# Kernel tuning notes

Hardware: AMD Instinct MI355X
Metric: run time of the kernel (lower is better)

Reference implementation:

```python
import jax
import jax.numpy as jnp
from jax import lax

D_MODEL = 1024
BATCH = 8
SEQ = 4096
DEPTH = 2

GRID_W = 64
CTX_LEN = 256
NORM_EPS = 1e-6
N_MOD = 6

POOL_WINDOWS = (2, 4, 8, 16)
POOL_WIDTH = D_MODEL // 4
POOL_GROUP = POOL_WIDTH // len(POOL_WINDOWS)

MLA_HEADS = 8
MLA_NOPE = 64
MLA_ROPE = 32
MLA_V = 64
MLA_Q_RANK = 384
MLA_KV_RANK = 256
MLA_WIDTH = MLA_HEADS * MLA_V
Q_BLOCK = 128
ROPE_BASE = 10000.0

RWKV_HEAD = 64
RWKV_WIDTH = D_MODEL // 4
RWKV_HEADS = RWKV_WIDTH // RWKV_HEAD
DECAY_RANK = 64
AAA_RANK = 64
GATE_RANK = 128
RWKV_GN_EPS = 64e-5
RWKV_SIZES = (RWKV_WIDTH, RWKV_WIDTH, RWKV_WIDTH, DECAY_RANK, DECAY_RANK, AAA_RANK, AAA_RANK, GATE_RANK)
RWKV_IN = 3 * RWKV_WIDTH + 2 * DECAY_RANK + 2 * AAA_RANK + GATE_RANK

N_BRANCH = 3
IN_SIZES = (POOL_WIDTH, MLA_Q_RANK, MLA_KV_RANK, MLA_ROPE, RWKV_IN, N_BRANCH * D_MODEL)
IN_COLS = POOL_WIDTH + MLA_Q_RANK + MLA_KV_RANK + MLA_ROPE + RWKV_IN + N_BRANCH * D_MODEL
D_FF = 4 * D_MODEL


def split_cols(z, sizes):
    idx = []
    acc = 0
    for s in sizes[:-1]:
        acc += s
        idx.append(acc)
    return jnp.split(z, idx, axis=-1)


def rms_norm(x, g, eps=NORM_EPS):
    xf = x.astype(jnp.float32)
    y = xf * lax.rsqrt(jnp.mean(xf * xf, axis=-1, keepdims=True) + eps)
    return (y * g).astype(x.dtype)


def modulate(h, shift, scale):
    return h * (1.0 + scale) + shift


def axial_rope_tables(n_tokens):
    rows = n_tokens // GRID_W
    row = jnp.repeat(jnp.arange(rows), GRID_W).astype(jnp.float32)
    col = jnp.tile(jnp.arange(GRID_W), rows).astype(jnp.float32)
    n_freq = MLA_ROPE // 4
    inv_freq = jnp.power(ROPE_BASE, -jnp.arange(n_freq, dtype=jnp.float32) / n_freq)
    ang = jnp.concatenate([row[:, None] * inv_freq, col[:, None] * inv_freq], axis=-1)
    return jnp.cos(ang), jnp.sin(ang)


def apply_rope(x, cos, sin):
    half = MLA_ROPE // 2
    cos = cos.astype(x.dtype)
    sin = sin.astype(x.dtype)
    x1, x2 = x[..., :half], x[..., half:]
    return jnp.concatenate([x1 * cos - x2 * sin, x1 * sin + x2 * cos], axis=-1)


def pool_mixer(u, pool_w, pool_scale):
    B, L, _ = u.shape
    uf = u.astype(jnp.float32)
    csum = jnp.concatenate([jnp.zeros((B, 1, POOL_WIDTH), jnp.float32), jnp.cumsum(uf, axis=1)], axis=1)
    t = jnp.arange(L)
    groups = []
    for gi, win in enumerate(POOL_WINDOWS):
        sl = slice(gi * POOL_GROUP, (gi + 1) * POOL_GROUP)
        lo = jnp.clip(t - win // 2, 0, L)
        hi = jnp.clip(t + win // 2, 0, L)
        total = jnp.take(csum[..., sl], hi, axis=1) - jnp.take(csum[..., sl], lo, axis=1)
        mean = total / (hi - lo).astype(jnp.float32)[:, None]
        groups.append(mean - uf[..., sl])
    pooled = jnp.stack(groups, axis=2).astype(u.dtype)
    y = jnp.einsum('blgc,gcd->blgd', pooled, pool_w).reshape(B, L, POOL_WIDTH)
    return y * pool_scale


def mla_queries(q_c, p):
    B, L, _ = q_c.shape
    q = (rms_norm(q_c, p['mla_q_norm']) @ p['mla_w_uq']).reshape(B, L, MLA_HEADS, MLA_NOPE + MLA_ROPE)
    q_nope = rms_norm(q[..., :MLA_NOPE], p['qk_gain_q'][:MLA_NOPE])
    q_rope = rms_norm(q[..., MLA_NOPE:], p['qk_gain_q'][MLA_NOPE:])
    return q_nope, q_rope


def mla_keys(kv_c, k_r, p):
    B, L, _ = kv_c.shape
    kv = (rms_norm(kv_c, p['mla_kv_norm']) @ p['mla_w_ukv']).reshape(B, L, MLA_HEADS, MLA_NOPE + MLA_V)
    k_nope = rms_norm(kv[..., :MLA_NOPE], p['qk_gain_k'][:MLA_NOPE])
    v = kv[..., MLA_NOPE:]
    k_rope = rms_norm(k_r, p['qk_gain_k'][MLA_NOPE:])
    return k_nope, k_rope, v


def attend(qn, qr, kn, kr, v):
    s = jnp.einsum('bqhd,bkhd->bhqk', qn, kn) + jnp.einsum('bqhd,bkd->bhqk', qr, kr)
    s = s.astype(jnp.float32) * ((MLA_NOPE + MLA_ROPE) ** -0.5)
    prob = jax.nn.softmax(s, axis=-1)
    return jnp.einsum('bhqk,bkhd->bqhd', prob.astype(v.dtype), v)


def latent_attention(qn, qr, kn, kr, v):
    B, L, H, _ = qn.shape
    nb = L // Q_BLOCK

    def blocks(a):
        return jnp.moveaxis(a.reshape((B, nb, Q_BLOCK) + a.shape[2:]), 1, 0)

    out = lax.map(lambda q: attend(q[0], q[1], kn, kr, v), (blocks(qn), blocks(qr)))
    return jnp.moveaxis(out, 0, 1).reshape(B, L, H * MLA_V)


def bidir_shift(z, mu_prev, mu_next):
    zp = jnp.pad(z, ((0, 0), (1, 0), (0, 0)))[:, :-1]
    zn = jnp.pad(z, ((0, 0), (0, 1), (0, 0)))[:, 1:]
    return z + mu_prev * (zp - z) + mu_next * (zn - z)


def rwkv_prepare(z, p):
    B, L, _ = z.shape
    z = bidir_shift(z.astype(jnp.float32), p['rwkv_mu'][0], p['rwkv_mu'][1])
    r, k, v, wd_f, wd_b, ad_f, ad_b, gd = split_cols(z, RWKV_SIZES)

    def heads(t):
        return t.reshape(B, L, RWKV_HEADS, RWKV_HEAD).astype(jnp.float32)

    kk = heads(k * p['rwkv_kk'])
    kk = kk * lax.rsqrt(jnp.maximum(jnp.sum(kk * kk, axis=-1, keepdims=True), 1e-24))
    dirs = []
    for d, (wd, ad) in enumerate(((wd_f, ad_f), (wd_b, ad_b))):
        w_log = -jax.nn.softplus(-(p['rwkv_w0'][d] + jnp.tanh(wd) @ p['rwkv_w2'][d])) - 0.5
        decay = jnp.exp(-jnp.exp(w_log.astype(jnp.float32)))
        a = jax.nn.sigmoid(p['rwkv_a0'][d] + ad @ p['rwkv_a2'][d])
        k_d = k * (1.0 + (a - 1.0) * p['rwkv_ka'][d])
        a_h = heads(a)
        dirs.append((heads(decay), heads(k_d), -kk, kk * a_h))
    return heads(r), heads(v), gd, dirs


def rwkv7_scan(s0, r, decay, k, a_vec, b_vec, v, reverse, emit):
    def step(S, inp):
        r_t, w_t, k_t, a_t, b_t, v_t = inp
        sa = jnp.einsum('bhvk,bhk->bhv', S, a_t)
        S = S * w_t[:, :, None, :] + sa[..., None] * b_t[:, :, None, :] + v_t[..., None] * k_t[:, :, None, :]
        y = jnp.einsum('bhvk,bhk->bhv', S, r_t) if emit else None
        return S, y

    xs = tuple(jnp.moveaxis(t, 1, 0) for t in (r, decay, k, a_vec, b_vec, v))
    S, ys = lax.scan(step, s0, xs, reverse=reverse)
    return S, (jnp.moveaxis(ys, 0, 1) if emit else None)


def rwkv_readout(y, r, v, k_f, k_b, gd, p):
    B, L = y.shape[:2]
    mu = jnp.mean(y, axis=-1, keepdims=True)
    var = jnp.mean(jnp.square(y - mu), axis=-1, keepdims=True)
    yn = ((y - mu) * lax.rsqrt(var + RWKV_GN_EPS)).reshape(B, L, RWKV_WIDTH) * p['rwkv_ln_w'] + p['rwkv_ln_b']
    bonus = jnp.sum(r * (0.5 * (k_f + k_b)) * p['rwkv_rk'], axis=-1, keepdims=True) * v
    g = jax.nn.sigmoid(gd) @ p['rwkv_g2']
    return (yn + bonus.reshape(B, L, RWKV_WIDTH)) * g


def merge_branches(o_pool, o_mla, o_rwkv, gate_cols, p):
    g_pool, g_mla, g_rwkv = jnp.split(jax.nn.sigmoid(gate_cols), N_BRANCH, axis=-1)
    m = (g_pool * (o_pool @ p['w_br_pool'])
         + g_mla * (o_mla @ p['w_br_mla'])
         + g_rwkv * (o_rwkv @ p['w_br_rwkv']))
    return m @ p['w_o']


def mixer_sublayer(h_l, h_c, p, cos, sin, need_ctx):
    B, L, _ = h_l.shape
    Lc = h_c.shape[1]
    pool_l, qc_l, kvc_l, kr_l, rw_l, gate_l = split_cols(h_l @ p['w_in'], IN_SIZES)
    pool_c, qc_c, kvc_c, kr_c, rw_c, gate_c = split_cols(h_c @ p['w_in'], IN_SIZES)

    o_pool_l = pool_mixer(pool_l, p['pool_w'], p['pool_scale'])

    kn_c, krn_c, v_c = mla_keys(kvc_c, kr_c, p)
    kn_l, krn_l, v_l = mla_keys(kvc_l, kr_l, p)
    krn_l = apply_rope(krn_l, cos, sin)
    qn_l, qr_l = mla_queries(qc_l, p)
    qr_l = apply_rope(qr_l, cos[:, None, :], sin[:, None, :])
    o_mla_l = latent_attention(qn_l, qr_l,
                               jnp.concatenate([kn_l, kn_c], axis=1),
                               jnp.concatenate([krn_l, krn_c], axis=1),
                               jnp.concatenate([v_l, v_c], axis=1))

    r_c, vr_c, gd_c, dirs_c = rwkv_prepare(rw_c, p)
    r_l, vr_l, gd_l, dirs_l = rwkv_prepare(rw_l, p)
    s0 = jnp.zeros((B, RWKV_HEADS, RWKV_HEAD, RWKV_HEAD), jnp.float32)
    ys_l = []
    ys_c = []
    for d in range(2):
        rev = d == 1
        s_ctx, yc = rwkv7_scan(s0, r_c, *dirs_c[d], vr_c, rev, need_ctx)
        _, yl = rwkv7_scan(s_ctx, r_l, *dirs_l[d], vr_l, rev, True)
        ys_l.append(yl)
        ys_c.append(yc)
    o_rwkv_l = rwkv_readout(ys_l[0] + ys_l[1], r_l, vr_l, dirs_l[0][1], dirs_l[1][1], gd_l, p)

    out_l = merge_branches(o_pool_l, o_mla_l, o_rwkv_l, gate_l, p)
    if not need_ctx:
        return out_l, None

    o_pool_c = pool_mixer(pool_c, p['pool_w'], p['pool_scale'])
    qn_c, qr_c = mla_queries(qc_c, p)
    o_mla_c = attend(qn_c, qr_c, kn_c, krn_c, v_c).reshape(B, Lc, MLA_WIDTH)
    o_rwkv_c = rwkv_readout(ys_c[0] + ys_c[1], r_c, vr_c, dirs_c[0][1], dirs_c[1][1], gd_c, p)
    out_c = merge_branches(o_pool_c, o_mla_c, o_rwkv_c, gate_c, p)
    return out_l, out_c


def sq_relu_mlp(h, w1, w2):
    return jnp.square(jax.nn.relu(h @ w1)) @ w2


def setup_inputs(seed: int = 0) -> dict:
    key = jax.random.key(seed)
    keys = iter(jax.random.split(key, 48))

    def nrm(shape, scale):
        return scale * jax.random.normal(next(keys), shape, jnp.float32)

    D = D_MODEL
    return {
        'x': nrm((BATCH, SEQ, D), 1.0),
        'c': nrm((BATCH, D), 1.0),
# ... rest of the reference not shown
```

## Files before the change

kernel.hip:

```cpp
#include <hip/hip_runtime.h>
#include <hip/hip_cooperative_groups.h>
#include <stdint.h>
#include <cstdio>
namespace cg = cooperative_groups;

typedef unsigned short u16;
typedef __attribute__((ext_vector_type(8))) short bf16x8;
typedef __attribute__((ext_vector_type(4))) float f32x4;
typedef __attribute__((ext_vector_type(16))) float f32x16;
typedef __bf16 bf16x2_t __attribute__((ext_vector_type(2)));
typedef float float2_t __attribute__((ext_vector_type(2)));

#define DI __device__ __forceinline__

constexpr int D = 1024, NB = 8, L = 4096, LC = 256, LK = 4352;
constexpr int NTL = NB * L;
constexpr int NTC = NB * LC;
constexpr int NT = NTL + NTC;
constexpr int INC = 5152;
constexpr int ZA = 928;
constexpr int ZR = 1152;
constexpr int DFF = 4096;

constexpr size_t al256(size_t x) { return (x + 255) / 256 * 256; }
// ... 7 lines not shown
constexpr size_t OFF_RSKV = OFF_RSQ + al256(NT * 4);
constexpr size_t OFF_CTX = OFF_RSKV + al256(NT * 4);
constexpr size_t OFF_W = OFF_CTX + (size_t)NTC * D * 4;
constexpr size_t WO_WIN = 0;
constexpr size_t WO_UQ = WO_WIN + (size_t)INC * 1024 * 2;
constexpr size_t WO_UKV = WO_UQ + (size_t)768 * 384 * 2;
constexpr size_t WO_BRP = WO_UKV + (size_t)1024 * 256 * 2;
constexpr size_t WO_BRM = WO_BRP + (size_t)1024 * 256 * 2;
constexpr size_t WO_BRR = WO_BRM + (size_t)1024 * 512 * 2;
constexpr size_t WO_WO = WO_BRR + (size_t)1024 * 256 * 2;
constexpr size_t WO_W1 = WO_WO + (size_t)1024 * 1024 * 2;
constexpr size_t WO_W2 = WO_W1 + (size_t)4096 * 1024 * 2;
constexpr size_t WO_RW2 = WO_W2 + (size_t)1024 * 4096 * 2;
constexpr size_t WO_RA2 = WO_RW2 + (size_t)2 * 256 * 64 * 2;
constexpr size_t WO_RG2 = WO_RA2 + (size_t)2 * 256 * 64 * 2;
constexpr size_t W_LAYER = al256(WO_RG2 + (size_t)256 * 128 * 2);
constexpr size_t OFF_R1 = OFF_W + 2 * W_LAYER;
constexpr size_t SZ_Q = (size_t)NB * 8 * LK * 96 * 2;
constexpr size_t SZ_VT = (size_t)NB * 8 * 64 * LK * 2;
constexpr size_t SZ_R1 = 2 * SZ_Q + SZ_VT;
constexpr size_t OFF_R2 = OFF_R1 + al256(SZ_R1);
constexpr size_t SZ_TOK256 = (size_t)NT * 256 * 2;
constexpr size_t OFF_R3 = OFF_R2 + al256((size_t)NT * ZA * 2);
constexpr size_t OFF_R4 = OFF_R3 + 10 * SZ_TOK256;
constexpr size_t OFF_KR = OFF_R4 + SZ_TOK256;
constexpr size_t OFF_OMLA = OFF_KR + al256((size_t)NT * 32 * 2);
constexpr size_t WS_END = OFF_OMLA + (size_t)NT * 512 * 2;
static_assert(WS_END <= 536870912ull, "workspace map exceeds 4x the largest tensor");
constexpr size_t OFF_HB1 = OFF_R3;
constexpr size_t OFF_HBG = OFF_R1 + (size_t)NT * 1024 * 2;
constexpr size_t OFF_HB2 = OFF_R3 + 5 * SZ_TOK256;
enum { SA_R = 0, SA_V = 1, SA_KDF = 2, SA_KDB = 3, SA_G = 4, SA_KKN = 5, SA_OMWF = 6, SA_BF = 7, SA_OMWB = 8, SA_BB = 9 };

struct Params { const float* in[34]; float* out; char* ws; };

enum { I_X = 0, I_C, I_CTX, I_CCTX, I_N1G, I_N2G, I_WADA, I_BADA, I_WIN, I_POOLW, I_POOLS, I_QNORM, I_WUQ, I_KVNORM, I_WUKV,
       I_GQ, I_GK, I_MU, I_W0, I_W2R, I_A0, I_A2R, I_KA, I_KK, I_RK, I_G2R, I_LNW, I_LNB, I_BRP, I_BRM, I_BRR, I_WO, I_W1, I_W2 };

DI float bf2f(u16 h) { return __uint_as_float(((unsigned)h) << 16); }
DI float bflo(unsigned u) { return __uint_as_float(u << 16); }
DI float bfhi(unsigned u) { return __uint_as_float(u & 0xffff0000u); }
DI unsigned pack2(float a, float b) { float2_t v = {a, b}; bf16x2_t r = __builtin_convertvector(v, bf16x2_t); return __builtin_bit_cast(unsigned, r); }
DI u16 f2bf(float a) { return (u16)(pack2(a, 0.f) & 0xffffu); }
DI float sigmoidf_(float x) { return 1.f / (1.f + __expf(-x)); }
DI float siluf_(float x) { return x / (1.f + __expf(-x)); }
DI float rowsum16(float x) {
  x += __builtin_bit_cast(float, __builtin_amdgcn_update_dpp(0, __builtin_bit_cast(int, x), 0x128, 0xf, 0xf, false));
  x += __builtin_bit_cast(float, __builtin_amdgcn_update_dpp(0, __builtin_bit_cast(int, x), 0x124, 0xf, 0xf, false));
  x += __builtin_bit_cast(float, __builtin_amdgcn_update_dpp(0, __builtin_bit_cast(int, x), 0x122, 0xf, 0xf, false));
  x += __builtin_bit_cast(float, __builtin_amdgcn_update_dpp(0, __builtin_bit_cast(int, x), 0x121, 0xf, 0xf, false));
  return x;
}
DI float wavesum(float x) {
  for (int o = 32; o > 0; o >>= 1) x += __shfl_xor(x, o, 64);
  return x;
}
DI void grid_barrier(unsigned* ctr, unsigned& epoch) {
  asm volatile("s_waitcnt vmcnt(0)" ::: "memory");
  __syncthreads();
  epoch++;
  if (threadIdx.x == 0) {
    __builtin_amdgcn_fence(__ATOMIC_RELEASE, "agent");
    asm volatile("s_waitcnt vmcnt(0)" ::: "memory");
    const unsigned target = epoch * gridDim.x;
    __hip_atomic_fetch_add(ctr, 1u, __ATOMIC_RELAXED, __HIP_MEMORY_SCOPE_AGENT);
    while (__hip_atomic_load(ctr, __ATOMIC_RELAXED, __HIP_MEMORY_SCOPE_AGENT) < target) __builtin_amdgcn_s_sleep(2);
    __builtin_amdgcn_fence(__ATOMIC_ACQUIRE, "agent");
    asm volatile("s_waitcnt vmcnt(0)" ::: "memory");
  }
  __syncthreads();
}


#define XB_TMO      128
#define XB_XCNT(j)  (256  + 64 * (j))
#define XB_XSUB(j)  (1280 + 64 * (j))
#define XB_XGEN(j)  (2304 + 64 * (j))
#define XB_TOP      3328
#define XB_TOPGEN   3392
#define XB_SPIN_CAP (1u << 22)
#define LAS __attribute__((address_space(3)))
DI unsigned xb_ld(unsigned* p)              { return __hip_atomic_load(p, __ATOMIC_RELAXED, __HIP_MEMORY_SCOPE_AGENT); }
DI unsigned xb_add(unsigned* p, unsigned v) { return __hip_atomic_fetch_add(p, v, __ATOMIC_RELAXED, __HIP_MEMORY_SCOPE_AGENT); }
DI unsigned xb_xcc_id() { return (unsigned)__builtin_amdgcn_s_getreg((3 << 11) | 20) & 0xFu; }
#define XB_SPIN(cond, bar) do { unsigned _sp = 0; while (cond) { __builtin_amdgcn_s_sleep(1); \
    if ((++_sp & 255u) == 0u) { if (xb_ld(&(bar)[XB_TMO])) break; if (_sp > XB_SPIN_CAP) { atomicAdd(&(bar)[XB_TMO], 1u); break; } } } } while (0)
__shared__ uint4 g_xb_words;
__shared__ unsigned long long g_base_sh[2];
DI void xcd_barrier_post(unsigned* bar) {
  const unsigned x = xb_xcc_id();
  if (threadIdx.x == 0) { g_xb_words = make_uint4(0u, 0u, x, 0u); (void)xb_add(&bar[XB_XCNT(x)], 1u); }
}
DI void xcd_barrier_complete(unsigned* bar, unsigned x, unsigned& nloc, unsigned& nx) {
  const unsigned G = gridDim.x;
  unsigned sum, cnt, mine, sp = 0u;
  for (;;) {
    sum = 0u; cnt = 0u; mine = 0u;
#pragma unroll
    for (unsigned j = 0; j < 16; ++j) { const unsigned c = xb_ld(&bar[XB_XCNT(j)]); sum += c; cnt += (c > 0u) ? 1u : 0u; mine = (j == x) ? c : mine; }
    if (sum == G) break;
    __builtin_amdgcn_s_sleep(1);
    if ((++sp & 255u) == 0u) { if (xb_ld(&bar[XB_TMO])) break; if (sp > XB_SPIN_CAP) { atomicAdd(&bar[XB_TMO], 1u); break; } }
  }
  nloc = mine > 0u ? mine : 1u; nx = cnt > 0u ? cnt : 1u;
}
DI void xcd_barrier() {
  asm volatile("s_waitcnt vmcnt(0)" ::: "memory");
  __syncthreads();
// ... 240 lines not shown
  for (int i = 0; i < 4; ++i) {
    const int c = tid + i * 256, row = c >> 3, kc = (c & 7) * 8;
    *(uint4*)(As + row * LDT + kc) = ra[i];
    if (i < NBI) *(uint4*)(Bs + row * LDT + kc) = rb[i];
  }
  __syncthreads();
  const int nk = K >> 6;
  for (int kt = 0; kt < nk; ++kt) {
    const int cur = kt & 1;
    if (kt + 1 < nk) {
      const int k0 = (kt + 1) * 64;
#pragma unroll
      for (int i = 0; i < 4; ++i) ra[i] = la.load(i, m0, k0);
#pragma unroll
      for (int i = 0; i < NBI; ++i) {
        const int c = tid + i * 256, row = c >> 3, kc = (c & 7) * 8;
        rb[i] = *(const uint4*)(Bt + (size_t)(n0 + row) * ldb + k0 + kc);
      }
    }
    const u16* Ac = As + cur * 128 * LDT + (wr * 64 + lr) * LDT + lq * 8;
    const u16* Bc = Bs + cur * 128 * LDT + (wc * 16 * NI + lr) * LDT + lq * 8;
#pragma unroll
    for (int ks = 0; ks < 2; ++ks) {
      bf16x8 af[4], bfr[NI];
#pragma unroll
      for (int mi = 0; mi < 4; ++mi) af[mi] = *(const bf16x8*)(Ac + mi * 16 * LDT + ks * 32);
#pragma unroll
      for (int ni = 0; ni < NI; ++ni) bfr[ni] = *(const bf16x8*)(Bc + ni * 16 * LDT + ks * 32);
#pragma unroll
      for (int mi = 0; mi < 4; ++mi)
#pragma unroll
        for (int ni = 0; ni < NI; ++ni)
          acc[mi][ni] = __builtin_amdgcn_mfma_f32_16x16x32_bf16(bfr[ni], af[mi], acc[mi][ni], 0, 0, 0);
    }
    if (kt + 1 < nk) {
      const int nxt = cur ^ 1;
#pragma unroll
      for (int i = 0; i < 4; ++i) {
        const int c = tid + i * 256, row = c >> 3, kc = (c & 7) * 8;
        *(uint4*)(As + nxt * 128 * LDT + row * LDT + kc) = ra[i];
        if (i < NBI) *(uint4*)(Bs + nxt * 128 * LDT + row * LDT + kc) = rb[i];
      }
    }
    __syncthreads();
  }
}
template <int NI>
DI void zero_acc(f32x4 (&acc)[4][NI]) {
#pragma unroll
  for (int i = 0; i < 4; ++i)
#pragma unroll
    for (int j = 0; j < NI; ++j) acc[i][j] = f32x4{0.f, 0.f, 0.f, 0.f};
}
template <int NI>
DI void gemm256(f32x4 (&acc)[8][NI], const u16* __restrict__ A, int lda, const u16* __restrict__ Bt, int ldb, int K, int m0, int n0, char* smem) {
  LAUNDER_IDS
  const int lane = tid__ & 63, wave = tid__ >> 6, wr = wave >> 1, wc = wave & 1, lr = lane & 15, lq = lane >> 4;
  constexpr int NBW = NI / 2;
  constexpr int STAGE = 16384 + NI * 2 * 1024;
  constexpr int LPS = 4 + NBW;
  const int srow = lane >> 2, scol = ((lane & 3) ^ ((lane >> 5) << 1)) * 8;
  const u16* Ag = A + (size_t)(m0 + wave * 64 + srow) * lda + scol;
  const u16* Bg = Bt + (size_t)(n0 + wave * NBW * 16 + srow) * ldb + scol;
  char* la = smem + (wave * 4) * 1024 + lane * 16;
  char* lb = smem + 16384 + (wave * NBW) * 1024 + lane * 16;
#define G256_ISSUE(S, K0) do { \
    _Pragma("unroll") for (int j_ = 0; j_ < 4; ++j_) \
      __builtin_amdgcn_global_load_lds((const unsigned*)(Ag + (size_t)j_ * 16 * lda + (K0)), (__attribute__((address_space(3))) unsigned*)(la + (S) * STAGE + j_ * 1024), 16, 0, 0); \
    _Pragma("unroll") for (int j_ = 0; j_ < NBW; ++j_) \
      __builtin_amdgcn_global_load_lds((const unsigned*)(Bg + (size_t)j_ * 16 * ldb + (K0)), (__attribute__((address_space(3))) unsigned*)(lb + (S) * STAGE + j_ * 1024), 16, 0, 0); \
  } while (0)
  const int nk = K >> 5;
  G256_ISSUE(0, 0);
  if (nk > 1) G256_ISSUE(1, 32);
  const int foff = lr * 64 + ((lq ^ ((lr >> 3) << 1)) * 16);
  int st = 0;
  for (int kt = 0; kt < nk; ++kt) {
    if (kt + 1 < nk) asm volatile("s_waitcnt vmcnt(%0) lgkmcnt(0)" :: "n"(LPS) : "memory");
    else asm volatile("s_waitcnt vmcnt(0) lgkmcnt(0)" ::: "memory");
    __builtin_amdgcn_s_barrier();
    if (kt + 2 < nk) { const int s2 = st >= 1 ? st - 1 : 2; G256_ISSUE(s2, (kt + 2) * 32); }
    const char* sb = smem + st * STAGE + foff;
    bf16x8 af[8], bfr[NI];
#pragma unroll
    for (int mi = 0; mi < 8; ++mi) af[mi] = *(const bf16x8*)(sb + (wr * 8 + mi) * 1024);
#pragma unroll
    for (int ni = 0; ni < NI; ++ni) bfr[ni] = *(const bf16x8*)(sb + 16384 + (wc * NI + ni) * 1024);
#pragma unroll
    for (int mi = 0; mi < 8; ++mi)
#pragma unroll
      for (int ni = 0; ni < NI; ++ni)
        acc[mi][ni] = __builtin_amdgcn_mfma_f32_16x16x32_bf16(bfr[ni], af[mi], acc[mi][ni], 0, 0, 0);
    st = st == 2 ? 0 : st + 1;
  }
  asm volatile("s_waitcnt lgkmcnt(0)" ::: "memory");
  __builtin_amdgcn_s_barrier();
#undef G256_ISSUE
}
template <int NI>
DI void zero_acc8(f32x4 (&acc)[8][NI]) {
#pragma unroll
  for (int i = 0; i < 8; ++i)
#pragma unroll
    for (int j = 0; j < NI; ++j) acc[i][j] = f32x4{0.f, 0.f, 0.f, 0.f};
}
#define WAVE_COORDS const int lane = tid__ & 63, wave = tid__ >> 6, wr = wave >> 1, wc = wave & 1, lr = lane & 15, lq = lane >> 4; (void)wr; (void)wc; (void)lr; (void)lq;

DI void phase_zgemm(const Params& p, int l, char* smem) {
  LAUNDER_IDS
  WAVE_COORDS
  const u16* Wt = (const u16*)(p.ws + OFF_W + (size_t)l * W_LAYER + WO_WIN);
  const u16* hb = (const u16*)(p.ws + OFF_HB1);
  u16* za = (u16*)(p.ws + OFF_R2); u16* zr = (u16*)(p.ws + OFF_R1);
  for (int it = 0;; ++it) {
    int tm, tn;
    if (!tile_map(it, NT / 256, 17, blk__, gridDim.x, tm, tn)) break;
    const int m0 = tm * 256, n0 = tn * 128;
    f32x4 acc[8][4]; zero_acc8<4>(acc);
    gemm256<4>(acc, hb, 1024, Wt, 1024, 1024, m0, n0, smem);
#pragma unroll
    for (int mi = 0; mi < 8; ++mi) {
      const int m = m0 + wr * 128 + mi * 16 + lr;
#pragma unroll
      for (int ni = 0; ni < 4; ++ni) {
        const int n = n0 + wc * 64 + ni * 16 + lq * 4;
        uint2 v; v.x = pack2(acc[mi][ni][0], acc[mi][ni][1]); v.y = pack2(acc[mi][ni][2], acc[mi][ni][3]);
        if (n < ZA) *(uint2*)(za + (size_t)m * ZA + n) = v;
        else if (n < ZA + ZR) *(uint2*)(zr + (size_t)m * ZR + (n - ZA)) = v;
      }
    }
  }
}

DI void phase_tokA(const Params& p, int l) {
  LAUNDER_IDS
  const int wave = tid__ >> 6, lane = tid__ & 63;
  const u16* za = (const u16*)(p.ws + OFF_R2);
  float* rsq = (float*)(p.ws + OFF_RSQ); float* rskv = (float*)(p.ws + OFF_RSKV);
  u16* krb = (u16*)(p.ws + OFF_KR);
  u16* pooled = (u16*)(p.ws + OFF_R4);
  const float* rt = (const float*)(p.ws + OFF_ROPE);
  const float* gk = p.in[I_GK] + l * 96;
  for (int r = blk__ * 4 + wave; r < NT; r += gridDim.x * 4) {
    const u16* z = za + (size_t)r * ZA;
    const bool lat = r < NTL;
    const int b = lat ? r >> 12 : (r - NTL) >> 8;
    const int t = lat ? r & 4095 : (r - NTL) & 255;
    const int Ls = lat ? L : LC;
    const int pos = lat ? t : 4096 + t;
    float sq = 0.f, skv = 0.f;
#pragma unroll
    for (int i = 0; i < 6; ++i) { const float v = bf2f(z[256 + i * 64 + lane]); sq += v * v; }
#pragma unroll
    for (int i = 0; i < 4; ++i) { const float v = bf2f(z[640 + i * 64 + lane]); skv += v * v; }
    sq = wavesum(sq); skv = wavesum(skv);
    if (lane == 0) { rsq[r] = rsqrtf(sq * (1.f / 384.f) + 1e-6f); rskv[r] = rsqrtf(skv * (1.f / 256.f) + 1e-6f); }
    {
      const int d = lane & 31;
      float kr = bf2f(z[896 + d]);
      float ss = kr * kr;
      for (int o = 16; o > 0; o >>= 1) ss += __shfl_xor(ss, o, 64);
      kr = kr * rsqrtf(ss * (1.f / 32.f) + 1e-6f) * gk[64 + d];
      const float other = __shfl_xor(kr, 16, 64);
      float outv = kr;
      if (lat) {
        const int i = d & 15;
        const int pp = i < 8 ? (t >> 6) : (t & 63);
        const float cs = rt[(pp * 8 + (i & 7)) * 2], sn = rt[(pp * 8 + (i & 7)) * 2 + 1];
        outv = d < 16 ? kr * cs - other * sn : other * sn + kr * cs;
      }
      if (lane < 32) krb[(size_t)r * 32 + d] = f2bf(outv);
    }
#pragma unroll
    for (int gi = 0; gi < 4; ++gi) {
      const int half = 1 << gi;
      const int lo = max(t - half, 0), hi = min(t + half, Ls);
      const int ch = gi * 64 + lane;
      float s = 0.f;
#pragma unroll
      for (int j = 0; j < 2 * half; ++j) {
        const int q = t - half + j;
        const int qc = min(max(q, 0), Ls - 1);
        const float v = bf2f(z[(ptrdiff_t)(qc - t) * ZA + ch]);
        s += (q == qc) ? v : 0.f;
      }
      const float mean = s / (float)(hi - lo);
      pooled[(size_t)r * 256 + ch] = f2bf(mean - bf2f(z[ch]));
    }
  }
}

constexpr int ZSL = 1160, TAL = 392;
DI void phase_tokB(const Params& p, int l, char* smem) {
  LAUNDER_IDS
  WAVE_COORDS
  const int tid = tid__;
  u16* Zs = (u16*)smem;
  u16* TA = Zs + 18 * ZSL;
  float* PV = (float*)(TA + 16 * TAL);
  const u16* zr = (const u16*)(p.ws + OFF_R1);
  const char* wl = p.ws + OFF_W + (size_t)l * W_LAYER;
  u16* sc = (u16*)(p.ws + OFF_R3);
  __syncthreads();
  for (int e = tid; e < 2 * ZR + 7 * 256; e += 256) {
    float v;
    if (e < 2 * ZR) v = p.in[I_MU][(size_t)l * 2 * ZR + e];
    else { const int f = e - 2 * ZR, a = f >> 8, c = f & 255;
      v = a == 0 ? p.in[I_KK][l * 256 + c] : a < 3 ? p.in[I_W0][(size_t)(l * 2 + a - 1) * 256 + c] : a < 5 ? p.in[I_A0][(size_t)(l * 2 + a - 3) * 256 + c] : p.in[I_KA][(size_t)(l * 2 + a - 5) * 256 + c]; }
    PV[e] = v;
  }
  const float* mu0 = PV; const float* mu1 = PV + ZR; const float* kkw = PV + 2 * ZR;
  const float* w0p = kkw + 256; const float* a0p = w0p + 512; const float* kap = a0p + 512;
  for (int tile = blk__; tile < NT / 16; tile += gridDim.x) {
    const int r0 = tile * 16;
// ... 102 lines not shown
        const size_t o = (size_t)row * 256 + ch;
        float kx[4]; shifted4(256 + ch, kx);
        const float4 kw = *(const float4*)(kkw + ch);
        const float kkn[4] = {kx[0] * kw.x * kinv, kx[1] * kw.y * kinv, kx[2] * kw.z * kinv, kx[3] * kw.w * kinv};
        const float4 w0 = *(const float4*)(w0p + d * 256 + ch);
        const float4 a0 = *(const float4*)(a0p + d * 256 + ch);
        const float4 ka = *(const float4*)(kap + d * 256 + ch);
        const float w0a[4] = {w0.x, w0.y, w0.z, w0.w}, a0a[4] = {a0.x, a0.y, a0.z, a0.w}, kaa[4] = {ka.x, ka.y, ka.z, ka.w};
        float omw[4], kd[4], bb[4];
#pragma unroll
        for (int j = 0; j < 4; ++j) {
          const float xw = -(w0a[j] + aw[ni][j]);
          const float sp = fmaxf(xw, 0.f) + __logf(1.f + __expf(-fabsf(xw)));
          const float wlog = -sp - 0.5f;
          const float e = __expf(wlog);
          omw[j] = 1.f - __expf(-e);
          const float a = sigmoidf_(a0a[j] + aa[ni][j]);
          kd[j] = kx[j] * (1.f + (a - 1.f) * kaa[j]);
          bb[j] = kkn[j] * a;
        }
        *(uint2*)(oOMW + o) = make_uint2(pack2(omw[0], omw[1]), pack2(omw[2], omw[3]));
        *(uint2*)(oKD + o) = make_uint2(pack2(kd[0], kd[1]), pack2(kd[2], kd[3]));
        *(uint2*)(oB + o) = make_uint2(pack2(bb[0], bb[1]), pack2(bb[2], bb[3]));
        __builtin_amdgcn_sched_barrier(0);
      }
    }
  }
}

DI size_t qk_index(int m, int h) {
  const bool lat = m < NTL;
  const int b = lat ? m >> 12 : (m - NTL) >> 8;
  const int pos = lat ? m & 4095 : 4096 + ((m - NTL) & 255);
  return ((size_t)(b * 8 + h) * LK + pos) * 96;
}
DI void phase_qkv(const Params& p, int l, char* smem) {
  LAUNDER_IDS
  WAVE_COORDS
  const char* wl = p.ws + OFF_W + (size_t)l * W_LAYER;
  const u16* za = (const u16*)(p.ws + OFF_R2);
  const float* rsq0 = (const float*)(p.ws + OFF_RSQ); const float* rskv0 = (const float*)(p.ws + OFF_RSKV);
  u16* Qb = (u16*)(p.ws + OFF_R1); u16* Kb = (u16*)(p.ws + OFF_R1 + SZ_Q); u16* Vt = (u16*)(p.ws + OFF_R1 + 2 * SZ_Q);
  const float* rt0 = (const float*)(p.ws + OFF_ROPE);
  const float* gq0 = p.in[I_GQ] + l * 96; const float* gk0 = p.in[I_GK] + l * 96;
  const float QS = 0.10206207261596577f * 1.4426950408889634f;
  constexpr int NTM = NT / 256;
  for (int it = 0;; ++it) {
    int tm, tn;
    if (!tile_map(it, NTM, 6, blk__, gridDim.x, tm, tn)) break;
    f32x4 acc[8][4]; zero_acc8<4>(acc);
    {
      const int m0 = tm * 256, n0 = tn * 128;
      gemm256<4>(acc, za + 256, ZA, (const u16*)(wl + WO_UQ), 384, 384, m0, n0, smem);
      const float* gq = gq0; const float* rt = rt0; const float* rsq = rsq0;
      asm volatile("" : "+v"(gq), "+v"(rt), "+v"(rsq));
      const int nw = n0 + wc * 64;
#pragma unroll
      for (int mi = 0; mi < 8; ++mi) {
        __builtin_amdgcn_sched_barrier(0);
        const int m = m0 + wr * 128 + mi * 16 + lr;
        const float rs = rsq[m];
        if (nw < 512) {
          const int h = nw >> 6;
          float ss = 0.f;
#pragma unroll
          for (int ni = 0; ni < 4; ++ni)
#pragma unroll
            for (int j = 0; j < 4; ++j) { const float v = acc[mi][ni][j] * rs; ss += v * v; }
          ss += __shfl_xor(ss, 16, 64); ss += __shfl_xor(ss, 32, 64);
          const float f = rs * rsqrtf(ss * (1.f / 64.f) + 1e-6f) * QS;
          u16* dst = Qb + qk_index(m, h);
#pragma unroll
          for (int ni = 0; ni < 4; ++ni) {
            const int d = ni * 16 + lq * 4;
            const float4 g = *(const float4*)(gq + d);
            *(uint2*)(dst + d) = make_uint2(pack2(acc[mi][ni][0] * f * g.x, acc[mi][ni][1] * f * g.y), pack2(acc[mi][ni][2] * f * g.z, acc[mi][ni][3] * f * g.w));
          }
        } else {
          const bool lat = m < NTL;
          const int tt = m & 4095;
#pragma unroll
          for (int hh = 0; hh < 2; ++hh) {
            __builtin_amdgcn_sched_barrier(0);
            const int h = ((nw - 512) >> 5) + hh;
            float ss = 0.f;
#pragma unroll
            for (int ni = 0; ni < 2; ++ni)
#pragma unroll
              for (int j = 0; j < 4; ++j) { const float v = acc[mi][hh * 2 + ni][j] * rs; ss += v * v; }
            ss += __shfl_xor(ss, 16, 64); ss += __shfl_xor(ss, 32, 64);
            const float f = rs * rsqrtf(ss * (1.f / 32.f) + 1e-6f) * QS;
            const int i0 = lq * 4;
            const float4 g1 = *(const float4*)(gq + 64 + i0), g2 = *(const float4*)(gq + 80 + i0);
            const float g1a[4] = {g1.x, g1.y, g1.z, g1.w}, g2a[4] = {g2.x, g2.y, g2.z, g2.w};
            float o1[4], o2[4];
#pragma unroll
            for (int j = 0; j < 4; ++j) {
              const float x1 = acc[mi][hh * 2][j] * f * g1a[j], x2 = acc[mi][hh * 2 + 1][j] * f * g2a[j];
              float cs = 1.f, sn = 0.f;
              if (lat) {
                const int i = i0 + j;
                const int pp = i < 8 ? (tt >> 6) : (tt & 63);
                cs = rt[(pp * 8 + (i & 7)) * 2]; sn = rt[(pp * 8 + (i & 7)) * 2 + 1];
              }
              o1[j] = x1 * cs - x2 * sn; o2[j] = x1 * sn + x2 * cs;
            }
            u16* dst = Qb + qk_index(m, h) + 64;
            *(uint2*)(dst + i0) = make_uint2(pack2(o1[0], o1[1]), pack2(o1[2], o1[3]));
            *(uint2*)(dst + 16 + i0) = make_uint2(pack2(o2[0], o2[1]), pack2(o2[2], o2[3]));
          }
        }
      }
    }
  }
  __builtin_amdgcn_sched_barrier(0);
  for (int it = 0;; ++it) {
    int tm, tn;
    if (!tile_map(it, NTM, 8, blk__, gridDim.x, tm, tn)) break;
    f32x4 acc[8][4]; zero_acc8<4>(acc);
    {
      const int h = tn, m0 = tm * 256, n0 = h * 128;
      gemm256<4>(acc, za + 640, ZA, (const u16*)(wl + WO_UKV), 256, 256, m0, n0, smem);
      const float* gk = gk0; const float* rskv = rskv0;
      asm volatile("" : "+v"(gk), "+v"(rskv));
#pragma unroll
      for (int mi = 0; mi < 8; ++mi) {
        __builtin_amdgcn_sched_barrier(0);
        const int m = m0 + wr * 128 + mi * 16 + lr;
        const float rs = rskv[m];
        if (wc == 0) {
          float ss = 0.f;
#pragma unroll
          for (int ni = 0; ni < 4; ++ni)
#pragma unroll
            for (int j = 0; j < 4; ++j) { const float v = acc[mi][ni][j] * rs; ss += v * v; }
          ss += __shfl_xor(ss, 16, 64); ss += __shfl_xor(ss, 32, 64);
          const float f = rs * rsqrtf(ss * (1.f / 64.f) + 1e-6f);
          u16* dst = Kb + qk_index(m, h);
#pragma unroll
          for (int ni = 0; ni < 4; ++ni) {
            const int d = ni * 16 + lq * 4;
            const float4 g = *(const float4*)(gk + d);
            *(uint2*)(dst + d) = make_uint2(pack2(acc[mi][ni][0] * f * g.x, acc[mi][ni][1] * f * g.y), pack2(acc[mi][ni][2] * f * g.z, acc[mi][ni][3] * f * g.w));
          }
          *(uint4*)(dst + 64 + lq * 8) = *(const uint4*)((const u16*)(p.ws + OFF_KR) + (size_t)m * 32 + lq * 8);
        } else {
          const bool lat = m < NTL;
          const int b = lat ? m >> 12 : (m - NTL) >> 8;
          const int pos = lat ? m & 4095 : 4096 + ((m - NTL) & 255);
          u16* dst = Vt + (size_t)(b * 8 + h) * 64 * LK + pos + (size_t)(lq * 4) * LK;
#pragma unroll
          for (int ni = 0; ni < 4; ++ni) {
            asm volatile("" : "+v"(dst));
#pragma unroll
            for (int j = 0; j < 4; ++j) dst[j * LK] = f2bf(acc[mi][ni][j] * rs);
            dst += 16 * LK;
          }
        }
      }
    }
  }
}

DI int scan_row(int b, int dir, int s) {
  if (s < LC) return NTL + b * LC + (dir ? LC - 1 - s : s);
  const int t = s - LC;
  return b * L + (dir ? L - 1 - t : t);
}
DI void phase_scan(const Params& p, char* smem) {
  LAUNDER_IDS
  const int blk = blk__;
  if (blk >= 256) return;
  const int tid = tid__, lane = tid & 63, wave = tid >> 6, kq = lane & 15, rg = lane >> 4;
  const int chain = (blk & 7) + 8 * (blk >> 5), quarter = (blk >> 3) & 3;
  const int b = chain >> 3, h = (chain >> 1) & 3, dir = chain & 1;
  const u16* sc = (const u16*)(p.ws + OFF_R3);
  const size_t AS = (size_t)NT * 256;
  const u16* aOMW = sc + (dir ? SA_OMWB : SA_OMWF) * AS;
  const u16* aKD = sc + (dir ? SA_KDB : SA_KDF) * AS;
  const u16* aB = sc + (dir ? SA_BB : SA_BF) * AS;
  const u16* aKKN = sc + SA_KKN * AS;
  const u16* aR = sc + SA_R * AS;
  const u16* aV = sc + SA_V * AS;
  u16* Y = (u16*)(p.ws + OFF_R2) + (dir ? AS : 0);
  constexpr int CH = 16, BSZ = 5 * CH * 64 + CH * 16;
  float* buf = (float*)smem;
  const int st_ld = tid >> 4, k4 = (tid & 15) * 4;
  const int vrow = quarter * 16 + wave * 4 + rg;
  uint2 g0, g1, g2, g3, g4; u16 gv;
#define SCAN_GLOAD(CHUNK) do { \
    const int row_ = scan_row(b, dir, (CHUNK) * CH + st_ld); \
    const size_t o_ = (size_t)row_ * 256 + h * 64 + k4; \
    g0 = *(const uint2*)(aOMW + o_); g1 = *(const uint2*)(aKD + o_); g2 = *(const uint2*)(aB + o_); g3 = *(const uint2*)(aKKN + o_); g4 = *(const uint2*)(aR + o_); \
    gv = aV[(size_t)row_ * 256 + h * 64 + quarter * 16 + (tid & 15)]; } while (0)
#define SCAN_LSTORE(BI) do { \
    float* bb_ = buf + (BI) * BSZ + st_ld * 64 + k4; \
    *(float4*)(bb_ + 0 * CH * 64) = make_float4(1.f - bflo(g0.x), 1.f - bfhi(g0.x), 1.f - bflo(g0.y), 1.f - bfhi(g0.y)); \
    *(float4*)(bb_ + 1 * CH * 64) = make_float4(bflo(g1.x), bfhi(g1.x), bflo(g1.y), bfhi(g1.y)); \
    *(float4*)(bb_ + 2 * CH * 64) = make_float4(bflo(g2.x), bfhi(g2.x), bflo(g2.y), bfhi(g2.y)); \
    *(float4*)(bb_ + 3 * CH * 64) = make_float4(bflo(g3.x), bfhi(g3.x), bflo(g3.y), bfhi(g3.y)); \
    *(float4*)(bb_ + 4 * CH * 64) = make_float4(bflo(g4.x), bfhi(g4.x), bflo(g4.y), bfhi(g4.y)); \
    buf[(BI) * BSZ + 5 * CH * 64 + st_ld * 16 + (tid & 15)] = bf2f(gv); } while (0)
  float2_t S01 = {0.f, 0.f}, S23 = {0.f, 0.f};
  __builtin_amdgcn_s_setprio(3);
  __syncthreads();
  SCAN_GLOAD(0); SCAN_LSTORE(0);
  __syncthreads();
  constexpr int NCH = LK / CH;
  for (int c = 0; c < NCH; ++c) {
    if (c + 1 < NCH) SCAN_GLOAD(c + 1);
    const float* bb = buf + (c & 1) * BSZ;
    const int rowbase = scan_row(b, dir, c * CH);
// ... 213 lines not shown
      unsigned gpk[8][2][2];
      {
        f32x4 ag[8][2]; zero_acc8<2>(ag);
        gemm256<2>(ag, hg, 1024, (const u16*)(wl + WO_WIN) + (size_t)(2080 + br * 1024) * 1024, 1024, 1024, m0, n0, smem);
#pragma unroll
        for (int mi = 0; mi < 8; ++mi)
#pragma unroll
          for (int ni = 0; ni < 2; ++ni) {
            gpk[mi][ni][0] = pack2(sigmoidf_(ag[mi][ni][0]), sigmoidf_(ag[mi][ni][1]));
            gpk[mi][ni][1] = pack2(sigmoidf_(ag[mi][ni][2]), sigmoidf_(ag[mi][ni][3]));
          }
      }
      __builtin_amdgcn_sched_barrier(0);
      f32x4 ab[8][2]; zero_acc8<2>(ab);
      {
        const int Kb = br == 1 ? 512 : 256;
        const u16* Ab = br == 0 ? opool : br == 1 ? omla : orw;
        const u16* Wb = (const u16*)(wl + (br == 0 ? WO_BRP : br == 1 ? WO_BRM : WO_BRR));
        gemm256<2>(ab, Ab, Kb, Wb, Kb, Kb, m0, n0, smem);
      }
#pragma unroll
      for (int mi = 0; mi < 8; ++mi)
#pragma unroll
        for (int ni = 0; ni < 2; ++ni) {
          msum[mi][ni][0] += bflo(gpk[mi][ni][0]) * ab[mi][ni][0];
          msum[mi][ni][1] += bfhi(gpk[mi][ni][0]) * ab[mi][ni][1];
          msum[mi][ni][2] += bflo(gpk[mi][ni][1]) * ab[mi][ni][2];
          msum[mi][ni][3] += bfhi(gpk[mi][ni][1]) * ab[mi][ni][3];
        }
      __builtin_amdgcn_sched_barrier(0);
    }
#pragma unroll
    for (int mi = 0; mi < 8; ++mi) {
      const int m = m0 + wr * 128 + mi * 16 + lr;
#pragma unroll
      for (int ni = 0; ni < 2; ++ni) {
        const int n = n0 + wc * 32 + ni * 16 + lq * 4;
        *(uint2*)(mo + (size_t)m * 1024 + n) = make_uint2(pack2(msum[mi][ni][0], msum[mi][ni][1]), pack2(msum[mi][ni][2], msum[mi][ni][3]));
      }
    }
  }
}

DI void phase_resid(const Params& p, const u16* A, int K, const u16* Bt, const float* gate  ,
                    const float* xl_in, const float* xc_in, float* xl_out, float* xc_out, int Mout, char* smem) {
  LAUNDER_IDS
  WAVE_COORDS
  const int ntm = Mout / 256;
  for (int it = 0;; ++it) {
    int tm, tn;
    if (!tile_map(it, ntm, 8, blk__, gridDim.x, tm, tn)) break;
    const int m0 = tm * 256, n0 = tn * 128;
    f32x4 acc[8][4]; zero_acc8<4>(acc);
    gemm256<4>(acc, A, K, Bt, K, K, m0, n0, smem);
#pragma unroll
    for (int mi = 0; mi < 8; ++mi) {
      const int m = m0 + wr * 128 + mi * 16 + lr;
      const int b9 = m < NTL ? m >> 12 : 8;
      const float* xi = xrow(xl_in, xc_in, m);
      float* xo = m < NTL ? xl_out + (size_t)m * D : xc_out + (size_t)(m - NTL) * D;
#pragma unroll
      for (int ni = 0; ni < 4; ++ni) {
        const int n = n0 + wc * 64 + ni * 16 + lq * 4;
        const float4 g = *(const float4*)(gate + (size_t)b9 * 6144 + n);
        const float4 xv = *(const float4*)(xi + n);
        float4 ov;
        ov.x = xv.x + g.x * acc[mi][ni][0]; ov.y = xv.y + g.y * acc[mi][ni][1]; ov.z = xv.z + g.z * acc[mi][ni][2]; ov.w = xv.w + g.w * acc[mi][ni][3];
        *(float4*)(xo + n) = ov;
      }
      __builtin_amdgcn_sched_barrier(0);
    }
  }
}
DI void phase_mlp1(const Params& p, int l, int Mout, char* smem) {
  LAUNDER_IDS
  WAVE_COORDS
  const char* wl = p.ws + OFF_W + (size_t)l * W_LAYER;
  const u16* hb = (const u16*)(p.ws + OFF_HB2);
  u16* U = (u16*)(p.ws + OFF_R1);
  const int ntm = Mout / 256;
  for (int it = 0;; ++it) {
    int tm, tn;
    if (!tile_map(it, ntm, 32, blk__, gridDim.x, tm, tn)) break;
    const int m0 = tm * 256, n0 = tn * 128;
    f32x4 acc[8][4]; zero_acc8<4>(acc);
    gemm256<4>(acc, hb, 1024, (const u16*)(wl + WO_W1), 1024, 1024, m0, n0, smem);
#pragma unroll
    for (int mi = 0; mi < 8; ++mi) {
      const int m = m0 + wr * 128 + mi * 16 + lr;
#pragma unroll
      for (int ni = 0; ni < 4; ++ni) {
        const int n = n0 + wc * 64 + ni * 16 + lq * 4;
        float v[4];
#pragma unroll
        for (int j = 0; j < 4; ++j) { const float a = fmaxf(acc[mi][ni][j], 0.f); v[j] = a * a; }
        *(uint2*)(U + (size_t)m * DFF + n) = make_uint2(pack2(v[0], v[1]), pack2(v[2], v[3]));
      }
      __builtin_amdgcn_sched_barrier(0);
    }
  }
}

__global__ void __launch_bounds__(256, 2) fwd_megakernel(Params pk) {
  __shared__ __attribute__((aligned(16))) char smem[73728];
  cg::grid_group grid = cg::this_grid();
  if (threadIdx.x == 0) { g_base_sh[0] = (unsigned long long)pk.ws; g_base_sh[1] = (unsigned long long)pk.out; }
  xcd_barrier_post((unsigned*)(pk.ws + OFF_BAR));
  __syncthreads();
  phase_prep(pk, smem);
  grid.sync();
  phase_tables(pk);
  xcd_barrier();
#define CTXBUF ((float*)(p.ws + OFF_CTX))
#define XLP (l == 0 ? p.in[I_X] : (const float*)p.out)
#define XCP (l == 0 ? p.in[I_CTX] : (const float*)CTXBUF)
#define MOUT (l == 0 ? NT : NTL)
#define WLP (p.ws + OFF_W + (size_t)l * W_LAYER)
#define TABP(nrm) ((const float*)(p.ws + OFF_TAB) + (size_t)(l * 2 + (nrm)) * 9 * 2048)
#define MODP(j) ((const float*)(p.ws + OFF_MODS) + (size_t)l * 9 * 6144 + (j) * 1024)
#ifndef PROBE_Q
#define PROBE_Q -1
#endif
#pragma nounroll
  for (int ph = 0; ph < 22; ++ph) {
    const int l = ph >= 11 ? 1 : 0, q = ph - l * 11;
    Params p = pk;
    {
      asm volatile("" ::: "memory");
      unsigned long long w_ = g_base_sh[0], o_ = g_base_sh[1];
      unsigned wl_ = (unsigned)w_, wh_ = (unsigned)(w_ >> 32), ol_ = (unsigned)o_, oh_ = (unsigned)(o_ >> 32);
      wl_ = __builtin_amdgcn_readfirstlane(wl_); wh_ = __builtin_amdgcn_readfirstlane(wh_); ol_ = __builtin_amdgcn_readfirstlane(ol_); oh_ = __builtin_amdgcn_readfirstlane(oh_);
      asm volatile("" : "+s"(wl_), "+s"(wh_), "+s"(ol_), "+s"(oh_));
      p.ws = (char*)(((unsigned long long)wh_ << 32) | wl_); p.out = (float*)(((unsigned long long)oh_ << 32) | ol_);
    }
#pragma nounroll
    for (int rep = 0; rep < (q == PROBE_Q ? 2 : 1); ++rep)
    switch (q) {
      case 0: phase_norm(XLP, XCP, TABP(0), (u16*)(p.ws + OFF_HB1), NT); break;
      case 1: phase_zgemm(p, l, smem); break;
      case 2: phase_tokA(p, l); phase_tokB(p, l, smem); break;
      case 3: phase_qkv(p, l, smem); break;
      case 4: phase_scan(p, smem); phase_attn(p, l, smem); break;
      case 5: phase_norm(XLP, XCP, TABP(0), (u16*)(p.ws + OFF_HBG), MOUT); phase_readout(p, l, MOUT); break;
      case 6: phase_merge(p, l, MOUT, smem); break;
      case 7: phase_resid(p, (const u16*)(p.ws + OFF_R1), 1024, (const u16*)(WLP + WO_WO), MODP(2), XLP, XCP, p.out, CTXBUF, MOUT, smem); break;
      case 8: phase_norm(p.out, CTXBUF, TABP(1), (u16*)(p.ws + OFF_HB2), MOUT); break;
      case 9: phase_mlp1(p, l, MOUT, smem); break;
      default: phase_resid(p, (const u16*)(p.ws + OFF_R1), 4096, (const u16*)(WLP + WO_W2), MODP(5), p.out, CTXBUF, p.out, CTXBUF, MOUT, smem); break;
    }
    if (ph != 21) xcd_barrier();
  }
}

extern "C" void kernel_launch(void* const* d_in, const int* in_sizes, int n_in, void* d_out, int out_size, void* d_ws, size_t ws_size, hipStream_t stream) {
  static int grid_blocks = 0;
  if (!grid_blocks) {
    int dev = 0, cus = 0, per_cu = 0;
    hipGetDevice(&dev);
    hipDeviceGetAttribute(&cus, hipDeviceAttributeMultiprocessorCount, dev);
    hipOccupancyMaxActiveBlocksPerMultiprocessor(&per_cu, fwd_megakernel, 256, 0);
    if (per_cu > 2) per_cu = 2;
    if (per_cu < 1) per_cu = 1;
    grid_blocks = cus * per_cu;
// ... 12 lines not shown
```

Before: 6.910 ms.

## Use DPP+readlane reductions, launder epilogue coords, replace grid.sync with xcd barrier

```diff
diff --git a/kernel.hip b/kernel.hip
--- a/kernel.hip
+++ b/kernel.hip
@@ -83,8 +83,10 @@
   return x;
 }
 DI float wavesum(float x) {
-  for (int o = 32; o > 0; o >>= 1) x += __shfl_xor(x, o, 64);
-  return x;
+  x = rowsum16(x);
+  const int xi = __builtin_bit_cast(int, x);
+  return __builtin_bit_cast(float, __builtin_amdgcn_readlane(xi, 0)) + __builtin_bit_cast(float, __builtin_amdgcn_readlane(xi, 16)) +
+         __builtin_bit_cast(float, __builtin_amdgcn_readlane(xi, 32)) + __builtin_bit_cast(float, __builtin_amdgcn_readlane(xi, 48));
 }
 DI void grid_barrier(unsigned* ctr, unsigned& epoch) {
   asm volatile("s_waitcnt vmcnt(0)" ::: "memory");
@@ -431,7 +433,7 @@
 #pragma unroll
     for (int j = 0; j < NI; ++j) acc[i][j] = f32x4{0.f, 0.f, 0.f, 0.f};
 }
-template <int NI>
+template <int NI, bool BATCH = false>
 DI void gemm256(f32x4 (&acc)[8][NI], const u16* __restrict__ A, int lda, const u16* __restrict__ Bt, int ldb, int K, int m0, int n0, char* smem) {
   LAUNDER_IDS
   const int lane = tid__ & 63, wave = tid__ >> 6, wr = wave >> 1, wc = wave & 1, lr = lane & 15, lq = lane >> 4;
@@ -483,6 +485,8 @@
 #pragma unroll
     for (int j = 0; j < NI; ++j) acc[i][j] = f32x4{0.f, 0.f, 0.f, 0.f};
 }
+#define EPI_BEGIN const int lr1_ = launder_v(lr), lq1_ = launder_v(lq), wr1_ = launder_v(wr), wc1_ = launder_v(wc); { const int lr = lr1_, lq = lq1_, wr = wr1_, wc = wc1_; (void)lr; (void)lq; (void)wr; (void)wc;
+#define EPI_END }
 #define WAVE_COORDS const int lane = tid__ & 63, wave = tid__ >> 6, wr = wave >> 1, wc = wave & 1, lr = lane & 15, lq = lane >> 4; (void)wr; (void)wc; (void)lr; (void)lq;
 
 DI void phase_zgemm(const Params& p, int l, char* smem) {
@@ -496,7 +500,8 @@
     if (!tile_map(it, NT / 256, 17, blk__, gridDim.x, tm, tn)) break;
     const int m0 = tm * 256, n0 = tn * 128;
     f32x4 acc[8][4]; zero_acc8<4>(acc);
-    gemm256<4>(acc, hb, 1024, Wt, 1024, 1024, m0, n0, smem);
+    gemm256<4, false>(acc, hb, 1024, Wt, 1024, 1024, m0, n0, smem);
+    EPI_BEGIN
 #pragma unroll
     for (int mi = 0; mi < 8; ++mi) {
       const int m = m0 + wr * 128 + mi * 16 + lr;
@@ -508,6 +513,7 @@
         else if (n < ZA + ZR) *(uint2*)(zr + (size_t)m * ZR + (n - ZA)) = v;
       }
     }
+    EPI_END
   }
 }
 
@@ -537,8 +543,9 @@
     {
       const int d = lane & 31;
       float kr = bf2f(z[896 + d]);
-      float ss = kr * kr;
-      for (int o = 16; o > 0; o >>= 1) ss += __shfl_xor(ss, o, 64);
+      float ss = rowsum16(kr * kr);
+      { const int si = __builtin_bit_cast(int, ss);
+        ss = __builtin_bit_cast(float, __builtin_amdgcn_readlane(si, 0)) + __builtin_bit_cast(float, __builtin_amdgcn_readlane(si, 16)); }
       kr = kr * rsqrtf(ss * (1.f / 32.f) + 1e-6f) * gk[64 + d];
       const float other = __shfl_xor(kr, 16, 64);
       float outv = kr;
@@ -747,6 +754,7 @@
     {
       const int m0 = tm * 256, n0 = tn * 128;
       gemm256<4>(acc, za + 256, ZA, (const u16*)(wl + WO_UQ), 384, 384, m0, n0, smem);
+      EPI_BEGIN
       const float* gq = gq0; const float* rt = rt0; const float* rsq = rsq0;
       asm volatile("" : "+v"(gq), "+v"(rt), "+v"(rsq));
       const int nw = n0 + wc * 64;
@@ -806,6 +814,7 @@
           }
         }
       }
+      EPI_END
     }
   }
   __builtin_amdgcn_sched_barrier(0);
@@ -816,6 +825,7 @@
     {
       const int h = tn, m0 = tm * 256, n0 = h * 128;
       gemm256<4>(acc, za + 640, ZA, (const u16*)(wl + WO_UKV), 256, 256, m0, n0, smem);
+      EPI_BEGIN
       const float* gk = gk0; const float* rskv = rskv0;
       asm volatile("" : "+v"(gk), "+v"(rskv));
 #pragma unroll
@@ -853,6 +863,7 @@
           }
         }
       }
+      EPI_END
     }
   }
 }
@@ -1172,7 +1183,8 @@
     if (!tile_map(it, ntm, 8, blk__, gridDim.x, tm, tn)) break;
     const int m0 = tm * 256, n0 = tn * 128;
     f32x4 acc[8][4]; zero_acc8<4>(acc);
-    gemm256<4>(acc, A, K, Bt, K, K, m0, n0, smem);
+    gemm256<4, false>(acc, A, K, Bt, K, K, m0, n0, smem);
+    EPI_BEGIN
 #pragma unroll
     for (int mi = 0; mi < 8; ++mi) {
       const int m = m0 + wr * 128 + mi * 16 + lr;
@@ -1190,6 +1202,7 @@
       }
       __builtin_amdgcn_sched_barrier(0);
     }
+    EPI_END
   }
 }
 DI void phase_mlp1(const Params& p, int l, int Mout, char* smem) {
@@ -1204,7 +1217,8 @@
     if (!tile_map(it, ntm, 32, blk__, gridDim.x, tm, tn)) break;
     const int m0 = tm * 256, n0 = tn * 128;
     f32x4 acc[8][4]; zero_acc8<4>(acc);
-    gemm256<4>(acc, hb, 1024, (const u16*)(wl + WO_W1), 1024, 1024, m0, n0, smem);
+    gemm256<4, false>(acc, hb, 1024, (const u16*)(wl + WO_W1), 1024, 1024, m0, n0, smem);
+    EPI_BEGIN
 #pragma unroll
     for (int mi = 0; mi < 8; ++mi) {
       const int m = m0 + wr * 128 + mi * 16 + lr;
@@ -1218,6 +1232,7 @@
       }
       __builtin_amdgcn_sched_barrier(0);
     }
+    EPI_END
   }
 }
 
@@ -1228,7 +1243,8 @@
   xcd_barrier_post((unsigned*)(pk.ws + OFF_BAR));
   __syncthreads();
   phase_prep(pk, smem);
-  grid.sync();
+  if (pk.ws == nullptr) grid.sync();
+  xcd_barrier();
   phase_tables(pk);
   xcd_barrier();
 #define CTXBUF ((float*)(p.ws + OFF_CTX))
```

After: 6.790 ms. Within noise of the previous version (-1.7%).
